# Kernel optimization log

Hardware: AMD Instinct MI355X
Metric: run time of the kernel (lower is better)

Reference implementation:

```python
import math
import jax
import jax.numpy as jnp
from jax import lax


D_MODEL = 2048
BATCH = 2
SEQ = 16384
DEPTH = 2

GRID_W = 64
CTX_LEN = 256
N_EVEN = (DEPTH + 1) // 2
N_ODD = DEPTH // 2
NORM_EPS = 1e-6
DIFF_HEADS = 8
DIFF_QK_DIM = 64
DIFF_V_DIM = 2 * DIFF_QK_DIM
DIFF_SCALE = DIFF_QK_DIM ** -0.5
A_WIDTH = DIFF_HEADS * DIFF_V_DIM
Q_COLS = DIFF_HEADS * 2 * DIFF_QK_DIM
ROPE_THETA = 10000.0
ROPE_AXIS_DIM = DIFF_QK_DIM // 2
Q_BLOCK = 128
SUBLN_EPS = 1e-5
SGU_GROUPS = 8
SGU_CHUNK = 128
SGU_CH = 128
B_WIDTH = SGU_GROUPS * SGU_CH
LN_EPS = 1e-5
EVEN_SPLITS = (Q_COLS, 2 * Q_COLS, 2 * Q_COLS + A_WIDTH, 2 * Q_COLS + A_WIDTH + B_WIDTH)
EVEN_IN = 2 * Q_COLS + A_WIDTH + 2 * B_WIDTH
EVEN_OUT = A_WIDTH + B_WIDTH
HYENA_ORDER = 2
HYENA_WIDTH = D_MODEL
SHORT_CONV = 3
FILTER_EMB = 33
FILTER_BANDS = (FILTER_EMB - 1) // 2
FILTER_HIDDEN = 64
DECAY_TARGET = 1e-2
FAST_DECAY_PCT = 0.3
SLOW_DECAY_PCT = 1.5
MAX_DECAY = math.log(DECAY_TARGET) / FAST_DECAY_PCT
MIN_DECAY = math.log(DECAY_TARGET) / SLOW_DECAY_PCT
D_FF = ((8 * D_MODEL + 3 * 256 - 1) // (3 * 256)) * 256


def rms_norm(x, g, eps=NORM_EPS):
    x32 = x.astype(jnp.float32)
    y = x32 * lax.rsqrt(jnp.mean(x32 * x32, axis=-1, keepdims=True) + eps)
    return (y * g.astype(jnp.float32)).astype(x.dtype)


def layer_norm(x, g, b, eps=LN_EPS):
    x32 = x.astype(jnp.float32)
    mu = jnp.mean(x32, axis=-1, keepdims=True)
    var = jnp.mean(jnp.square(x32 - mu), axis=-1, keepdims=True)
    y = (x32 - mu) * lax.rsqrt(var + eps)
    return (y * g.astype(jnp.float32) + b.astype(jnp.float32)).astype(x.dtype)


def adaln(cond, w, b):
    m = jax.nn.silu(cond) @ w + b
    parts = jnp.split(m, 6, axis=-1)
    if m.ndim == 2:
        parts = [p[:, None, :] for p in parts]
    return parts


def modulate(h, shift, scale):
    return h * (1.0 + scale) + shift


def swiglu(h, w_gate, w_up, w_down):
    return (jax.nn.silu(h @ w_gate) * (h @ w_up)) @ w_down


def axial_rope_tables(n_tokens):
    rows = n_tokens // GRID_W
    row = jnp.repeat(jnp.arange(rows), GRID_W).astype(jnp.float32)
    col = jnp.tile(jnp.arange(GRID_W), rows).astype(jnp.float32)
    inv = 1.0 / (ROPE_THETA ** (jnp.arange(0, ROPE_AXIS_DIM, 2, dtype=jnp.float32) / ROPE_AXIS_DIM))
    ang_r = row[:, None] * inv
    ang_c = col[:, None] * inv
    return (jnp.cos(ang_r), jnp.sin(ang_r), jnp.cos(ang_c), jnp.sin(ang_c))


def _rotate(x, cos, sin):
    x1, x2 = jnp.split(x, 2, axis=-1)
    return jnp.concatenate([x1 * cos - x2 * sin, x2 * cos + x1 * sin], axis=-1)


def apply_axial_rope(x, tables):
    cr, sr, cc, sc = [t[None, :, None, None, :].astype(x.dtype) for t in tables]
    xr, xc = x[..., :ROPE_AXIS_DIM], x[..., ROPE_AXIS_DIM:]
    return jnp.concatenate([_rotate(xr, cr, sr), _rotate(xc, cc, sc)], axis=-1)


def diff_attend(q, k, v, lam):
    s = jnp.einsum('bqhmd,bkhmd->bhmqk', q, k).astype(jnp.float32) * DIFF_SCALE
    p = jax.nn.softmax(s, axis=-1)
    w = (p[:, :, 0] - lam * p[:, :, 1]).astype(v.dtype)
    return jnp.einsum('bhqk,bkhe->bqhe', w, v)


def diff_attention_blocked(q, k, v, lam):
    b, s = q.shape[0], q.shape[1]
    nblk = s // Q_BLOCK
    qb = q.reshape(b, nblk, Q_BLOCK, DIFF_HEADS, 2, DIFF_QK_DIM).swapaxes(0, 1)
    ob = lax.map(lambda qq: diff_attend(qq, k, v, lam), qb)
    return ob.swapaxes(0, 1).reshape(b, s, DIFF_HEADS, DIFF_V_DIM)


def diff_post(o, subln_g, lam_init):
    b, l = o.shape[0], o.shape[1]
    o = rms_norm(o, subln_g, eps=SUBLN_EPS) * (1.0 - lam_init)
    return o.reshape(b, l, A_WIDTH)


def spatial_gating(u, vg, norm_g, norm_b, w_s, b_s):
    b, l = u.shape[0], u.shape[1]
    n = l // SGU_CHUNK
    vv = layer_norm(vg.reshape(b, n, SGU_CHUNK, SGU_GROUPS, SGU_CH), norm_g, norm_b)
    mixed = jnp.einsum('gpq,bnqgc->bnpgc', w_s, vv) + b_s.T[:, :, None]
    return u * mixed.reshape(b, l, B_WIDTH)


def even_mixer(h_ctx, h_lat, w_in, w_out, lam_params, subln_g, sgu_norm_g, sgu_norm_b, sgu_w, sgu_b, layer_idx, need_ctx):
    lam_init = 0.8 - 0.6 * math.exp(-0.3 * layer_idx)
    lp = lam_params.astype(jnp.float32)
    lam = jnp.exp(jnp.sum(lp[0] * lp[1])) - jnp.exp(jnp.sum(lp[2] * lp[3])) + lam_init
    b, s = h_lat.shape[0], h_lat.shape[1]
    n_ctx = h_ctx.shape[1]
    q_l, k_l, v_l, u_l, g_l = jnp.split(h_lat @ w_in, EVEN_SPLITS, axis=-1)
    rope = axial_rope_tables(s)
    q_l = apply_axial_rope(q_l.reshape(b, s, DIFF_HEADS, 2, DIFF_QK_DIM), rope)
    k_l = apply_axial_rope(k_l.reshape(b, s, DIFF_HEADS, 2, DIFF_QK_DIM), rope)
    v_l = v_l.reshape(b, s, DIFF_HEADS, DIFF_V_DIM)
    if need_ctx:
        q_c, k_c, v_c, u_c, g_c = jnp.split(h_ctx @ w_in, EVEN_SPLITS, axis=-1)
    else:
        k_c, v_c = jnp.split(h_ctx @ w_in[:, Q_COLS:2 * Q_COLS + A_WIDTH], [Q_COLS], axis=-1)
    k_c = k_c.reshape(b, n_ctx, DIFF_HEADS, 2, DIFF_QK_DIM)
    v_c = v_c.reshape(b, n_ctx, DIFF_HEADS, DIFF_V_DIM)
    k_all = jnp.concatenate([k_c, k_l], axis=1)
    v_all = jnp.concatenate([v_c, v_l], axis=1)
    a_l = diff_post(diff_attention_blocked(q_l, k_all, v_all, lam), subln_g, lam_init)
    s_l = spatial_gating(jax.nn.gelu(u_l), jax.nn.gelu(g_l), sgu_norm_g, sgu_norm_b, sgu_w, sgu_b)
    y_lat = jnp.concatenate([a_l, s_l], axis=-1) @ w_out
    y_ctx = None
    if need_ctx:
        q_c = q_c.reshape(b, n_ctx, DIFF_HEADS, 2, DIFF_QK_DIM)
        a_c = diff_post(diff_attend(q_c, k_c, v_c, lam), subln_g, lam_init)
        s_c = spatial_gating(jax.nn.gelu(u_c), jax.nn.gelu(g_c), sgu_norm_g, sgu_norm_b, sgu_w, sgu_b)
        y_ctx = jnp.concatenate([a_c, s_c], axis=-1) @ w_out
    return y_ctx, y_lat


def short_conv(z, w, b):
    l = z.shape[1]
    half = SHORT_CONV // 2
    zp = jnp.pad(z, ((0, 0), (half, half), (0, 0)))
    y = b
    for j in range(SHORT_CONV):
        y = y + zp[:, j:j + l] * w[j]
    return y


def hyena_filters(l, w1, b1, w2, b2, w3, b3, freq, w4):
    f32 = jnp.float32
    t = jnp.linspace(0.0, 1.0, l, dtype=f32)[:, None]
    w = 2.0 * math.pi * jnp.arange(l, dtype=f32)[:, None] / l
    f = jnp.linspace(1e-4, FILTER_BANDS - 1, FILTER_BANDS, dtype=f32)[None, :]
    feats = jnp.concatenate([t, jnp.cos(f * w), -jnp.sin(f * w)], axis=-1)
    fr = freq.astype(f32)
    h = jnp.sin(fr[0] * (feats @ w1.astype(f32) + b1.astype(f32)))
    h = jnp.sin(fr[1] * (h @ w2.astype(f32) + b2.astype(f32)))
    h = jnp.sin(fr[2] * (h @ w3.astype(f32) + b3.astype(f32)))
    h = (h @ w4.astype(f32)).reshape(l, HYENA_ORDER, 2, HYENA_WIDTH)
    deltas = jnp.abs(jnp.linspace(MIN_DECAY, MAX_DECAY, HYENA_WIDTH, dtype=f32))
    h = h * jnp.exp(-t * deltas)[:, None, None, :]
    fwd, bwd = h[:, :, 0], h[:, :, 1]
    k2 = jnp.concatenate([fwd, jnp.zeros((1, HYENA_ORDER, HYENA_WIDTH), f32), bwd[1:][::-1]], axis=0)
    k2 = k2 / jnp.sum(jnp.abs(k2), axis=0, keepdims=True)
    return jnp.fft.rfft(k2, axis=0)


def fft_conv(z, kf):
    l = z.shape[1]
    zf = jnp.fft.rfft(z.astype(jnp.float32), n=2 * l, axis=1)
    y = jnp.fft.irfft(zf * kf[None], n=2 * l, axis=1)[:, :l]
    return y.astype(z.dtype)


def hyena_mixer(h, w_in, conv_w, conv_b, fw1, fb1, fw2, fb2, fw3, fb3, ffreq, fw4, fbias, w_out):
    l = h.shape[1]
    v, x1, x2 = jnp.split(short_conv(h @ w_in, conv_w, conv_b), 3, axis=-1)
    kf = hyena_filters(l, fw1, fb1, fw2, fb2, fw3, fb3, ffreq, fw4)
    y = v
    for n, gate in enumerate((x1, x2)):
        y = gate * (fft_conv(y, kf[:, n]) + y * fbias[n])
    return y @ w_out


def setup_inputs(seed: int = 0) -> dict:
    key = jax.random.key(seed)
    ks = iter(jax.random.split(key, 40))
    f32 = jnp.float32

    def nrm(shape, scale):
        return jax.random.normal(next(ks), shape, f32) * scale

    D = D_MODEL
    return {
        'x': nrm((BATCH, SEQ, D), 1.0),
        'c': nrm((BATCH, D), 1.0),
        'ctx': nrm((BATCH, CTX_LEN, D), 1.0),
        'c_ctx': nrm((D,), 1.0),
        'ada_w': nrm((DEPTH, D, 6 * D), 0.5 * D ** -0.5),
        'ada_b': nrm((DEPTH, 6 * D), 0.01),
        'norm1': 1.0 + nrm((DEPTH, D), 0.02),
        'norm2': 1.0 + nrm((DEPTH, D), 0.02),
        'ffn_w_gate': nrm((DEPTH, D, D_FF), D ** -0.5),
        'ffn_w_up': nrm((DEPTH, D, D_FF), D ** -0.5),
        'ffn_w_down': nrm((DEPTH, D_FF, D), D_FF ** -0.5),
        'e_w_in': nrm((N_EVEN, D, EVEN_IN), D ** -0.5),
        'e_w_out': nrm((N_EVEN, EVEN_OUT, D), EVEN_OUT ** -0.5),
        'e_lambda': nrm((N_EVEN, 4, DIFF_QK_DIM), 0.1),
        'e_subln': 1.0 + nrm((N_EVEN, DIFF_V_DIM), 0.02),
        'e_sgu_norm_g': 1.0 + nrm((N_EVEN, SGU_GROUPS, SGU_CH), 0.02),
        'e_sgu_norm_b': nrm((N_EVEN, SGU_GROUPS, SGU_CH), 0.02),
        'e_sgu_w': nrm((N_EVEN, SGU_GROUPS, SGU_CHUNK, SGU_CHUNK), SGU_CHUNK ** -0.5),
        'e_sgu_b': 1.0 + nrm((N_EVEN, SGU_GROUPS, SGU_CHUNK), 0.02),
        'o_w_in': nrm((N_ODD, D, 3 * HYENA_WIDTH), D ** -0.5),
        'o_conv_w': nrm((N_ODD, SHORT_CONV, 3 * HYENA_WIDTH), SHORT_CONV ** -0.5),
        'o_conv_b': nrm((N_ODD, 3 * HYENA_WIDTH), 0.02),
        'o_filt_w1': nrm((N_ODD, FILTER_EMB, FILTER_HIDDEN), FILTER_EMB ** -0.5),
        'o_filt_b1': nrm((N_ODD, FILTER_HIDDEN), 0.02),
        'o_filt_w2': nrm((N_ODD, FILTER_HIDDEN, FILTER_HIDDEN), FILTER_HIDDEN ** -0.5),
        'o_filt_b2': nrm((N_ODD, FILTER_HIDDEN), 0.02),
        'o_filt_w3': nrm((N_ODD, FILTER_HIDDEN, FILTER_HIDDEN), FILTER_HIDDEN ** -0.5),
        'o_filt_b3': nrm((N_ODD, FILTER_HIDDEN), 0.02),
        'o_filt_freq': 1.0 + nrm((N_ODD, 3, FILTER_HIDDEN), 0.02),
        'o_filt_w4': nrm((N_ODD, FILTER_HIDDEN, HYENA_ORDER * 2 * HYENA_WIDTH), FILTER_HIDDEN ** -0.5),
        'o_filt_bias': nrm((N_ODD, HYENA_ORDER, HYENA_WIDTH), 0.5),
        'o_w_out': nrm((N_ODD, HYENA_WIDTH, D), HYENA_WIDTH ** -0.5),
        'final_norm': 1.0 + nrm((D,), 0.02),
# ... rest of the reference not shown
```

## Files before the change

kernel.hip:

```cpp
#include <hip/hip_runtime.h>
#include <hip/hip_cooperative_groups.h>
#include <cstdio>
#include <cstdint>
namespace cg = cooperative_groups;
#ifndef N_LAUNCH_MODE
#define N_LAUNCH_MODE 1
#endif
constexpr int DM = 2048, SEQ = 16384, NB = 2, MLAT = NB * SEQ  , NCTX = 256, MCTX = NB * NCTX  , MALL = MLAT + MCTX  ;
constexpr int DFF = 5632, EVEN_IN = 5120, HY_IN = 6144;
constexpr float MIN_DECAY_F = -3.0701134573253945f, MAX_DECAY_F = -15.350567286626973f;
__device__ __forceinline__ int opaque_tid() { int t = threadIdx.x; asm volatile("" : "+v"(t)); return t; }
namespace pg8 {
#define PG8_LAS __attribute__((address_space(3)))
typedef unsigned short bf16_t;
typedef short bf16x8 __attribute__((ext_vector_type(8)));
typedef float f32x4 __attribute__((ext_vector_type(4)));
typedef unsigned u32x4 __attribute__((ext_vector_type(4)));
constexpr int BM = 256, BK = 64, HALF = 128, HTB = HALF * BK * 2  , STAGE_BYTES = 8 * HTB, NXCD = 8, WGM = 8;

__host__ __device__ __forceinline__ int lds_byte(int r, int c) { const int st = (r >> 4) * 2 + (c >> 5), rr = r & 15, cc = c & 31, ob = rr * 64 + cc * 2; return st * 1024 + (ob ^ (((ob >> 9) & 1) << 5)); }
__host__ __device__ __forceinline__ void stage_rc(int b, int& R, int& C) { const int st = b / 1024, sb = b % 1024, swz = sb ^ (((sb >> 9) & 1) << 5); R = (st >> 1) * 16 + swz / 64; C = (st & 1) * 32 + (swz % 64) / 2; }
__host__ __device__ __forceinline__ int perm32(int rho) { const int n = rho >> 4, i = rho & 15; return 8 * (i >> 2) + 4 * n + (i & 3); }

struct Unit { int pm, pn; };
// ... 434 lines not shown
}
__device__ __forceinline__ void final_norm_rows(const LArgs& a) {
    const int tid = opaque_tid(), lane = tid & 63, wid = tid >> 6, gw = blockIdx.x * NWAVES + wid, NGW = gridDim.x * NWAVES;
    const float* nw = a.in(I_FNORM);
    f32x4 cs[8];
#pragma unroll
    for (int j = 0; j < 8; ++j) cs[j] = *(const f32x4*)(nw + 4 * lane + 256 * j);
    for (int chunk = gw; chunk < MLAT / 16; chunk += NGW) {
#pragma unroll 2
        for (int r = 0; r < 16; ++r) {
            const int row = chunk * 16 + r; const float* src = (const float*)(a.ws + WS_X) + (size_t)row * DM; f32x4 v[8]; float ss = 0.f;
#pragma unroll
            for (int j = 0; j < 8; ++j) { v[j] = *(const f32x4*)(src + 4 * lane + 256 * j); ss += (v[j].x * v[j].x + v[j].y * v[j].y) + (v[j].z * v[j].z + v[j].w * v[j].w); }
            const float rn = 1.f / sqrtf(wave_sum(ss) * (1.f / DM) + 1e-6f);
#pragma unroll
            for (int j = 0; j < 8; ++j) { const int col = 4 * lane + 256 * j; *(f32x4*)(a.out + (size_t)row * DM + col) = v[j] * rn * cs[j]; }
        }
    }
}

__device__ __forceinline__ void attn_phase(const LArgs& a, LAS unsigned char* lds) {
    const int tid = opaque_tid(), lane = tid & 63, wid = tid >> 6, pr = wid >> 1, mp = wid & 1, r32 = lane & 31, hi = lane >> 5;
    const bf16* Qg = (const bf16*)(a.ws + WS_Q); const bf16* Kg = (const bf16*)(a.ws + WS_K); const bf16* Vt = (const bf16*)(a.ws + WS_VT);
    bf16* act = (bf16*)(a.ws + WS_H);
    float lam;
    { const float* lp = a.in(I_ELAM); const float v = wave_sum(lp[lane] * lp[64 + lane]), w = wave_sum(lp[128 + lane] * lp[192 + lane]); lam = __expf(v) - __expf(w) + 0.2f; }
    constexpr int KROW = 272, VROW = 144, KBUF = 64 * KROW, VBUF = 128 * VROW, NT = 260;
    const int xaddr = (lane ^ 32) << 2;
    const int kappa = (r32 & 16) | ((r32 & 4) << 1) | ((r32 & 8) >> 1) | (r32 & 3);
    const int krow_t = tid >> 4, kch = tid & 15, vrow_t = tid >> 3, vch = tid & 7;
    const float* subln = a.in(I_ESUBLN);
    for (int u = blockIdx.x; u < 2048; u += gridDim.x) {
        const int bh = u >> 7, qb = u & 127, b = bh >> 3, h = bh & 7;
        const bf16* Qp = Qg + (size_t)(b * SEQ + qb * 128 + pr * 32 + r32) * 1024 + h * 128 + mp * 64 + hi * 8;
        bf16x8 qf[4];
#pragma unroll
        for (int ks = 0; ks < 4; ++ks) qf[ks] = *(const bf16x8*)(Qp + ks * 16);
        f32x16 o[4];
#pragma unroll
        for (int d = 0; d < 4; ++d)
#pragma unroll
            for (int r = 0; r < 16; ++r) o[d][r] = 0.f;
        float mrun = -1e30f, lrun = 0.f;
        const bf16* kgp = Kg + (size_t)krow_t * 1024 + h * 128 + kch * 8;
        const bf16* vgp = Vt + (size_t)(h * 128 + vrow_t) * MALL + vch * 8;
        u32x4 kreg[2], vreg[2];
#define ATT_LOAD(j) do { const int kb0_ = (j) < 4 ? b * NCTX + (j) * 64 : MCTX + b * SEQ + ((j) - 4) * 64; \
            kreg[0] = *(const u32x4*)(kgp + (size_t)kb0_ * 1024); kreg[1] = *(const u32x4*)(kgp + (size_t)(kb0_ + 32) * 1024); \
            vreg[0] = *(const u32x4*)(vgp + kb0_); vreg[1] = *(const u32x4*)(vgp + (size_t)64 * MALL + kb0_); } while (0)
#define ATT_STORE(kbuf, vbuf) do { LAS unsigned char* kb_ = lds + (kbuf) * KBUF; LAS unsigned char* vb_ = lds + 2 * KBUF + (vbuf) * VBUF; \
            *(LAS u32x4*)(kb_ + krow_t * KROW + kch * 16) = kreg[0]; *(LAS u32x4*)(kb_ + (krow_t + 32) * KROW + kch * 16) = kreg[1]; \
            *(LAS u32x4*)(vb_ + vrow_t * VROW + vch * 16) = vreg[0]; *(LAS u32x4*)(vb_ + (vrow_t + 64) * VROW + vch * 16) = vreg[1]; } while (0)
#define ATT_VRD(DST, vb_, kstep) do { _Pragma("unroll") for (int d = 0; d < 4; ++d) DST[d] = *(const LAS bf16x8*)((vb_) + (32 * d + r32) * VROW + (kstep) * 32 + hi * 16); } while (0)
#define ATT_VMM(SRC, kstep) do { const bf16x8 pf = __builtin_bit_cast(bf16x8, pw[kstep]); _Pragma("unroll") for (int d = 0; d < 4; ++d) o[d] = __builtin_amdgcn_mfma_f32_32x32x16_bf16(SRC[d], pf, o[d], 0, 0, 0); } while (0)
#define ATT_PV_PRE(vbuf) do { const LAS unsigned char* vb_ = lds + 2 * KBUF + (vbuf) * VBUF; ATT_VRD(vfa, vb_, 0); __builtin_amdgcn_sched_barrier(0); } while (0)
#define ATT_PV(vbuf, PRE) do { const LAS unsigned char* vb_ = lds + 2 * KBUF + (vbuf) * VBUF; \
            if (!(PRE)) ATT_VRD(vfa, vb_, 0); \
            ATT_VRD(vfb, vb_, 1); __builtin_amdgcn_sched_barrier(0); ATT_VMM(vfa, 0); __builtin_amdgcn_sched_barrier(0); \
            ATT_VRD(vfa, vb_, 2); __builtin_amdgcn_sched_barrier(0); ATT_VMM(vfb, 1); __builtin_amdgcn_sched_barrier(0); \
            ATT_VRD(vfb, vb_, 3); __builtin_amdgcn_sched_barrier(0); ATT_VMM(vfa, 2); __builtin_amdgcn_sched_barrier(0); \
            ATT_VMM(vfb, 3); } while (0)
        const bool late = wid >= 4;
        u32x4 pw[4]; bf16x8 vfa[4], vfb[4];
#pragma unroll
        for (int i = 0; i < 4; ++i) pw[i] = (u32x4){0u, 0u, 0u, 0u};
        ATT_LOAD(0); ATT_STORE(0, 0); __syncthreads();
        int vprev = 2, vcur = 0, vnext = 1;
        for (int j = 0; j < NT; ++j) {
            const int cur = j & 1;
            if (j + 1 < NT) ATT_LOAD(j + 1);
            if (late && j > 0) ATT_PV(vprev, 0);
            const LAS unsigned char* kb_ = lds + cur * KBUF;
            f32x16 s[2];
#pragma unroll
            for (int kb = 0; kb < 2; ++kb) {
#pragma unroll
                for (int r = 0; r < 16; ++r) s[kb][r] = 0.f;
#pragma unroll
                for (int ks = 0; ks < 4; ++ks) { const bf16x8 kf = *(const LAS bf16x8*)(kb_ + (32 * kb + kappa) * KROW + mp * 128 + ks * 32 + hi * 16);
                    s[kb] = __builtin_amdgcn_mfma_f32_32x32x16_bf16(kf, qf[ks], s[kb], 0, 0, 0); }
            }
            if (!late) ATT_PV_PRE(vcur);
            float mx = s[0][0];
#pragma unroll
            for (int r = 1; r < 16; ++r) mx = fmaxf(mx, s[0][r]);
#pragma unroll
            for (int r = 0; r < 16; ++r) mx = fmaxf(mx, s[1][r]);
            mx = fmaxf(mx, xor32_get(mx, xaddr));
            const float mnew = fmaxf(mrun, mx);
            if (__any(mnew > mrun)) {
                const float alpha = __builtin_amdgcn_exp2f(mrun - mnew); lrun *= alpha;
#pragma unroll
                for (int d = 0; d < 4; ++d)
#pragma unroll
                    for (int r = 0; r < 16; ++r) o[d][r] *= alpha;
                mrun = mnew;
            }
            float psum = 0.f;
#pragma unroll
            for (int kb = 0; kb < 2; ++kb)
#pragma unroll
                for (int r = 0; r < 16; ++r) { const float pv = __builtin_amdgcn_exp2f(s[kb][r] - mrun); s[kb][r] = pv; psum += pv; }
            lrun += psum;
#pragma unroll
            for (int kb = 0; kb < 2; ++kb)
#pragma unroll
                for (int g = 0; g < 2; ++g) {
                    u32x4 w4; w4.x = pg8::cvt_pk_bf16(s[kb][8 * g + 0], s[kb][8 * g + 1]); w4.y = pg8::cvt_pk_bf16(s[kb][8 * g + 2], s[kb][8 * g + 3]);
                    w4.z = pg8::cvt_pk_bf16(s[kb][8 * g + 4], s[kb][8 * g + 5]); w4.w = pg8::cvt_pk_bf16(s[kb][8 * g + 6], s[kb][8 * g + 7]);
                    pw[2 * kb + g] = w4;
                }
            if (!late) ATT_PV(vcur, 1);
            if (j + 1 < NT) ATT_STORE(cur ^ 1, vnext);
            __syncthreads();
            { const int t_ = vprev; vprev = vcur; vcur = vnext; vnext = t_; }
        }
        if (late) ATT_PV(vprev, 0);
        __syncthreads();
#undef ATT_LOAD
#undef ATT_STORE
#undef ATT_PV
#undef ATT_PV_PRE
#undef ATT_VRD
#undef ATT_VMM
        const float ltot = lrun + xor32_get(lrun, xaddr); const float inv = 1.f / ltot;
        LAS float* xch = (LAS float*)lds + pr * 4096;
        if (mp == 1) { const float f = inv * lam;
#pragma unroll
            for (int d = 0; d < 4; ++d)
#pragma unroll
                for (int r = 0; r < 16; ++r) xch[(d * 16 + r) * 64 + lane] = o[d][r] * f; }
        __syncthreads();
        if (mp == 0) {
            float ss = 0.f;
#pragma unroll
            for (int d = 0; d < 4; ++d)
#pragma unroll
                for (int r = 0; r < 16; ++r) { const float dv = o[d][r] * inv - xch[(d * 16 + r) * 64 + lane]; o[d][r] = dv; ss += dv * dv; }
            ss += xor32_get(ss, xaddr);
            const float rn = (1.f / sqrtf(ss * (1.f / 128.f) + 1e-5f)) * 0.8f;
            bf16* orow = act + (size_t)(b * SEQ + qb * 128 + pr * 32 + r32) * DM + h * 128;
#pragma unroll
            for (int d = 0; d < 4; ++d)
#pragma unroll
                for (int j4 = 0; j4 < 4; ++j4) { const int dv0 = 32 * d + 8 * j4 + 4 * hi; const f32x4 g = *(const f32x4*)(subln + dv0);
                    u32x2 w; w.x = pk2(o[d][4 * j4 + 0] * rn * g.x, o[d][4 * j4 + 1] * rn * g.y); w.y = pk2(o[d][4 * j4 + 2] * rn * g.z, o[d][4 * j4 + 3] * rn * g.w);
                    *(u32x2*)(orow + dv0) = w; }
        }
        __syncthreads();
    }
}

__device__ __forceinline__ void sgu_phase(const LArgs& a, LAS unsigned char* lds) {
    const int tid = opaque_tid(), lane = tid & 63, wid = tid >> 6;
    LAS float* Ws = (LAS float*)lds; LAS float* VV = Ws + 128 * 128;
    const bf16* Ug = (const bf16*)(a.ws + WS_U); const bf16* Gg = (const bf16*)(a.ws + WS_G); bf16* act = (bf16*)(a.ws + WS_H);
    for (int u = blockIdx.x; u < 2048; u += gridDim.x) {
        const int g = u & 7, row0 = (u >> 3) * 128;
        const f32x4* wsrc = (const f32x4*)(a.in(I_ESW) + (size_t)g * 16384);
#pragma unroll
        for (int i = 0; i < 8; ++i) ((LAS f32x4*)Ws)[tid + NTHR * i] = wsrc[tid + NTHR * i];
        const float ng0 = a.in(I_ESNG)[g * 128 + 2 * lane], ng1 = a.in(I_ESNG)[g * 128 + 2 * lane + 1], nb0 = a.in(I_ESNB)[g * 128 + 2 * lane], nb1 = a.in(I_ESNB)[g * 128 + 2 * lane + 1];
#pragma unroll
        for (int rr = 0; rr < 16; ++rr) {
            const int r = wid * 16 + rr; const unsigned pk = *(const unsigned*)(Gg + (size_t)(row0 + r) * 1024 + g * 128 + 2 * lane);
            const float x0 = bf2f(pk & 0xffffu), x1 = bf2f(pk >> 16);
            const float mean = wave_sum(x0 + x1) * (1.f / 128.f); const float d0 = x0 - mean, d1 = x1 - mean;
            const float rstd = 1.f / sqrtf(wave_sum(d0 * d0 + d1 * d1) * (1.f / 128.f) + 1e-5f);
            *(LAS f32x2*)(VV + r * 128 + 2 * lane) = (f32x2){d0 * rstd * ng0 + nb0, d1 * rstd * ng1 + nb1};
        }
        __syncthreads();
        const int c0 = 4 * (tid & 31), p0 = 8 * (tid >> 5);
        f32x4 acc[8];
#pragma unroll
        for (int i = 0; i < 8; ++i) acc[i] = (f32x4){0.f, 0.f, 0.f, 0.f};
        for (int q = 0; q < 128; q += 4) {
            f32x4 v[4];
#pragma unroll
            for (int qq = 0; qq < 4; ++qq) v[qq] = *(const LAS f32x4*)(VV + (q + qq) * 128 + c0);
#pragma unroll
            for (int i = 0; i < 8; ++i) { const f32x4 w = *(const LAS f32x4*)(Ws + (p0 + i) * 128 + q); acc[i] += v[0] * w.x + v[1] * w.y + v[2] * w.z + v[3] * w.w; }
        }
#pragma unroll
        for (int i = 0; i < 8; ++i) {
            const int p = p0 + i; const float bs = a.in(I_ESB)[g * 128 + p];
            const u32x2 uu = *(const u32x2*)(Ug + (size_t)(row0 + p) * 1024 + g * 128 + c0);
            const f32x4 o = (f32x4){bf2f(uu.x & 0xffffu), bf2f(uu.x >> 16), bf2f(uu.y & 0xffffu), bf2f(uu.y >> 16)} * (acc[i] + bs);
            u32x2 w; w.x = pk2(o.x, o.y); w.y = pk2(o.z, o.w);
            *(u32x2*)(act + (size_t)(row0 + p) * DM + 1024 + g * 128 + c0) = w;
        }
        __syncthreads();
    }
}

__device__ __forceinline__ void bfly_fwd(f32x2& x0, f32x2& x1, f32x2& x2, f32x2& x3, const f32x2 w1) {
    const f32x2 w2 = cmul(w1, w1);
    const f32x2 y0 = x0 + x2, y1 = x1 + x3, y2 = cmul(x0 - x2, w1), t = cmul(x1 - x3, w1); const f32x2 y3 = {t.y, -t.x};
    x0 = y0 + y1; x1 = cmul(y0 - y1, w2); x2 = y2 + y3; x3 = cmul(y2 - y3, w2);
}
__device__ __forceinline__ void bfly_inv(f32x2& x0, f32x2& x1, f32x2& x2, f32x2& x3, const f32x2 w2) {
    const f32x2 w = cmul(w2, w2);
    const f32x2 t1 = cmul(x1, w), t3 = cmul(x3, w);
    const f32x2 y0 = x0 + t1, y1 = x0 - t1, y2 = x2 + t3, y3 = x2 - t3;
    const f32x2 u2 = cmul(y2, w2), u3 = cmul(y3, w2); const f32x2 u3i = {-u3.y, u3.x};
    x0 = y0 + u2; x1 = y1 + u3i; x2 = y0 - u2; x3 = y1 - u3i;
}
__device__ __forceinline__ void fft_fwd(LAS f32x2* X, int tid) {
    const f32x2 R1 = {0.92387953251128674f, -0.38268343236508977f}, R2 = {0.70710678118654752f, -0.70710678118654752f}, R3 = {0.38268343236508977f, -0.92387953251128674f};
    for (int lgb = 10; lgb >= 2; lgb -= 4) {
        const int h = 1 << lgb; const float inv16h = 1.f / (float)(16 * h);
#pragma unroll 2
        for (int G = tid; G < 1024; G += NTHR) {
            const int j = G & (h - 1), base = ((G >> lgb) << (lgb + 4)) + j;
            f32x2 x[4][4];
#pragma unroll
            for (int a = 0; a < 4; ++a)
#pragma unroll
                for (int bb = 0; bb < 4; ++bb) x[a][bb] = X[base + a * 4 * h + bb * h];
            const float rev = (float)j * inv16h; const f32x2 wb = {__builtin_amdgcn_cosf(rev), -__builtin_amdgcn_sinf(rev)};
            bfly_fwd(x[0][0], x[1][0], x[2][0], x[3][0], wb);
            bfly_fwd(x[0][1], x[1][1], x[2][1], x[3][1], cmul(wb, R1));
            bfly_fwd(x[0][2], x[1][2], x[2][2], x[3][2], cmul(wb, R2));
            bfly_fwd(x[0][3], x[1][3], x[2][3], x[3][3], cmul(wb, R3));
            const f32x2 wb2 = cmul(wb, wb), wl = cmul(wb2, wb2);
#pragma unroll
            for (int a = 0; a < 4; ++a) bfly_fwd(x[a][0], x[a][1], x[a][2], x[a][3], wl);
#pragma unroll
            for (int a = 0; a < 4; ++a)
#pragma unroll
                for (int bb = 0; bb < 4; ++bb) X[base + a * 4 * h + bb * h] = x[a][bb];
        }
        __syncthreads();
    }
#pragma unroll 4
    for (int q = tid; q < 4096; q += NTHR) {
        const int i0 = 4 * q; f32x2 x0 = X[i0], x1 = X[i0 + 1], x2 = X[i0 + 2], x3 = X[i0 + 3];
        bfly_fwd(x0, x1, x2, x3, (f32x2){1.f, 0.f});
        X[i0] = x0; X[i0 + 1] = x1; X[i0 + 2] = x2; X[i0 + 3] = x3;
    }
    __syncthreads();
}
__device__ __forceinline__ void fft_inv(LAS f32x2* X, int tid) {
    const f32x2 R1 = {0.92387953251128674f, 0.38268343236508977f}, R2 = {0.70710678118654752f, 0.70710678118654752f}, R3 = {0.38268343236508977f, 0.92387953251128674f};
    for (int lga = 0; lga <= 8; lga += 4) {
        const int h = 1 << lga; const float inv16h = 1.f / (float)(16 * h);
#pragma unroll 2
        for (int G = tid; G < 1024; G += NTHR) {
            const int j = G & (h - 1), base = ((G >> lga) << (lga + 4)) + j;
            f32x2 x[4][4];
#pragma unroll
            for (int a = 0; a < 4; ++a)
#pragma unroll
                for (int bb = 0; bb < 4; ++bb) x[a][bb] = X[base + a * 4 * h + bb * h];
            const float rev = (float)j * inv16h; const f32x2 wb = {__builtin_amdgcn_cosf(rev), __builtin_amdgcn_sinf(rev)};
            const f32x2 wb2 = cmul(wb, wb), wl = cmul(wb2, wb2);
#pragma unroll
            for (int a = 0; a < 4; ++a) bfly_inv(x[a][0], x[a][1], x[a][2], x[a][3], wl);
            bfly_inv(x[0][0], x[1][0], x[2][0], x[3][0], wb);
            bfly_inv(x[0][1], x[1][1], x[2][1], x[3][1], cmul(wb, R1));
            bfly_inv(x[0][2], x[1][2], x[2][2], x[3][2], cmul(wb, R2));
            bfly_inv(x[0][3], x[1][3], x[2][3], x[3][3], cmul(wb, R3));
#pragma unroll
            for (int a = 0; a < 4; ++a)
#pragma unroll
                for (int bb = 0; bb < 4; ++bb) X[base + a * 4 * h + bb * h] = x[a][bb];
        }
        __syncthreads();
    }
#pragma unroll 4
    for (int q = tid; q < 4096; q += NTHR) {
        f32x2 x0 = X[q], x1 = X[q + 4096], x2 = X[q + 8192], x3 = X[q + 12288];
        const float rev = (float)q * (1.f / 16384.f);
        bfly_inv(x0, x1, x2, x3, (f32x2){__builtin_amdgcn_cosf(rev), __builtin_amdgcn_sinf(rev)});
        X[q] = x0; X[q + 4096] = x1; X[q + 8192] = x2; X[q + 12288] = x3;
    }
    __syncthreads();
}
__device__ __forceinline__ void pointwise_filter(const LAS f32x2* X, f32x4* Hs, float scale, int tid) {
#pragma unroll 2
    for (int s = tid; s < 8192; s += NTHR) {
        if (s == 0) { const f32x2 A = X[0], Cm = X[1]; Hs[0] = (f32x4){(A.x + A.y) * scale, (A.x - A.y) * scale, Cm.x * scale, -Cm.y * scale}; }
        else {
            const int i1 = 2 * s, i2 = i1 ^ ((1 << (31 - __clz(i1))) - 1); const int p = (int)(__brev((unsigned)i1) >> 18);
            const f32x2 A = X[i1], B = X[i2];
            const f32x2 E = {0.5f * (A.x + B.x), 0.5f * (A.y - B.y)}; const f32x2 Dm = {A.x - B.x, A.y + B.y}; const f32x2 O = {0.5f * Dm.y, -0.5f * Dm.x};
            const float rev = (float)p * (1.f / 32768.f); const float c = __builtin_amdgcn_cosf(rev), sn = __builtin_amdgcn_sinf(rev);
            const f32x2 WO = cmul((f32x2){c, -sn}, O);
            Hs[s] = (f32x4){(E.x + WO.x) * scale, (E.y + WO.y) * scale, (E.x - WO.x) * scale, -(E.y - WO.y) * scale};
        }
    }
    __syncthreads();
}
__device__ __forceinline__ void pointwise_data(LAS f32x2* X, const f32x4* Hs, int tid) {
#pragma unroll 4
    for (int s = tid; s < 8192; s += NTHR) {
        const f32x4 hh = Hs[s];
        if (s == 0) {
            const f32x2 A = X[0]; const float Y0 = (A.x + A.y) * hh.x, YM = (A.x - A.y) * hh.y; X[0] = (f32x2){0.5f * (Y0 + YM), 0.5f * (Y0 - YM)};
            const f32x2 Cm = X[1]; const f32x2 Y = cmul((f32x2){Cm.x, -Cm.y}, (f32x2){hh.z, hh.w}); X[1] = (f32x2){Y.x, -Y.y};
        } else {
            const int i1 = 2 * s, i2 = i1 ^ ((1 << (31 - __clz(i1))) - 1); const int p = (int)(__brev((unsigned)i1) >> 18);
            const f32x2 A = X[i1], B = X[i2];
            const f32x2 E = {0.5f * (A.x + B.x), 0.5f * (A.y - B.y)}; const f32x2 Dm = {A.x - B.x, A.y + B.y}; const f32x2 O = {0.5f * Dm.y, -0.5f * Dm.x};
            const float rev = (float)p * (1.f / 32768.f); const float c = __builtin_amdgcn_cosf(rev), sn = __builtin_amdgcn_sinf(rev);
            const f32x2 WO = cmul((f32x2){c, -sn}, O);
            const f32x2 Xk = E + WO; const f32x2 Xk2 = {E.x - WO.x, -(E.y - WO.y)};
            const f32x2 Yk = cmul(Xk, (f32x2){hh.x, hh.y}), Yk2 = cmul(Xk2, (f32x2){hh.z, hh.w});
            const f32x2 Ye = {0.5f * (Yk.x + Yk2.x), 0.5f * (Yk.y - Yk2.y)}; const f32x2 Dd = {Yk.x - Yk2.x, Yk.y + Yk2.y};
            const f32x2 Yo = cmul((f32x2){0.5f * c, 0.5f * sn}, Dd);
            X[i1] = (f32x2){Ye.x - Yo.y, Ye.y + Yo.x}; X[i2] = (f32x2){Ye.x + Yo.y, Yo.x - Ye.y};
        }
    }
    __syncthreads();
}
__device__ __forceinline__ void h8_to_f(const u32x4 raw, float* e) {
#pragma unroll
    for (int i = 0; i < 4; ++i) { const unsigned w = raw[i];
        e[2 * i] = (float)__builtin_bit_cast(_Float16, (unsigned short)(w & 0xffffu)); e[2 * i + 1] = (float)__builtin_bit_cast(_Float16, (unsigned short)(w >> 16)); }
}
struct Z10 { u32x4 raw; _Float16 zm, zp; };
__device__ __forceinline__ Z10 sconv8_load(const _Float16* z, int t0) {
    Z10 r; r.raw = *(const u32x4*)(z + t0); r.zm = z[t0 > 0 ? t0 - 1 : 0]; r.zp = z[t0 + 8 < SEQ ? t0 + 8 : SEQ - 1]; return r;
}
__device__ __forceinline__ void sconv8_calc(const Z10& r, int t0, float w0, float w1, float w2, float bias, float* y) {
    float e[10]; e[0] = t0 > 0 ? (float)r.zm : 0.f; e[9] = (t0 + 8 < SEQ) ? (float)r.zp : 0.f; h8_to_f(r.raw, e + 1);
#pragma unroll
    for (int i = 0; i < 8; ++i) y[i] = bias + w0 * e[i] + w1 * e[i + 1] + w2 * e[i + 2];
}
constexpr size_t HY_WG_BYTES = 262144 + 65536;
__device__ __forceinline__ void hyena_phase(const LArgs& a, LAS unsigned char* lds) {
    const int tid0 = opaque_tid(), lane = tid0 & 63, wid = tid0 >> 6;
    LAS f32x2* X = (LAS f32x2*)lds; LAS float* red = (LAS float*)(lds + 131072);
    const _Float16* ZT = (const _Float16*)(a.ws + WS_OV); const _Float16* KT = (const _Float16*)a.out;
    bf16* YT = (bf16*)(a.ws + WS_H);
    f32x4* Hs = (f32x4*)(a.ws + WS_HYSCR + (size_t)blockIdx.x * HY_WG_BYTES); f32x4* Ys = Hs + 16384;
    const float* cw = a.in(I_OCW); const float* cb = a.in(I_OCB);
    for (int c = blockIdx.x; c < 2048; c += gridDim.x) {
        int tid = tid0; asm volatile("" : "+v"(tid));
        const float dkc = -__builtin_fabsf(MIN_DECAY_F + (float)c * ((MAX_DECAY_F - MIN_DECAY_F) / 2047.f)) * (1.4426950408889634f / 16383.f);
        for (int n = 0; n < 2; ++n) {
            const _Float16* fw = KT + (size_t)(n * 4096 + c) * SEQ; const _Float16* bw = KT + (size_t)(n * 4096 + 2048 + c) * SEQ;
            float l1 = 0.f;
// ... 282 lines not shown
```

Before: 12.83 ms.

## Run SGU token-mixing matmul on bf16 MFMA instead of fp32 FMA

Result: no change. 12.63 ms (-1.6%).

```diff
diff --git a/kernel.hip b/kernel.hip
--- a/kernel.hip
+++ b/kernel.hip
@@ -610,14 +610,16 @@
 }
 
 __device__ __forceinline__ void sgu_phase(const LArgs& a, LAS unsigned char* lds) {
-    const int tid = opaque_tid(), lane = tid & 63, wid = tid >> 6;
-    LAS float* Ws = (LAS float*)lds; LAS float* VV = Ws + 128 * 128;
+    const int tid = opaque_tid(), lane = tid & 63, wid = tid >> 6, r32 = lane & 31, hi = lane >> 5;
+    constexpr int ROWB = 272;
+    LAS unsigned char* WsB = lds; LAS unsigned char* VVt = lds + 128 * ROWB;
     const bf16* Ug = (const bf16*)(a.ws + WS_U); const bf16* Gg = (const bf16*)(a.ws + WS_G); bf16* act = (bf16*)(a.ws + WS_H);
     for (int u = blockIdx.x; u < 2048; u += gridDim.x) {
         const int g = u & 7, row0 = (u >> 3) * 128;
         const f32x4* wsrc = (const f32x4*)(a.in(I_ESW) + (size_t)g * 16384);
 #pragma unroll
-        for (int i = 0; i < 8; ++i) ((LAS f32x4*)Ws)[tid + NTHR * i] = wsrc[tid + NTHR * i];
+        for (int i = 0; i < 8; ++i) { const int idx = tid + NTHR * i; const f32x4 w = wsrc[idx]; const int pr_ = idx >> 5, q4 = (idx & 31) * 4;
+            u32x2 pk; pk.x = pk2(w.x, w.y); pk.y = pk2(w.z, w.w); *(LAS u32x2*)(WsB + pr_ * ROWB + q4 * 2) = pk; }
         const float ng0 = a.in(I_ESNG)[g * 128 + 2 * lane], ng1 = a.in(I_ESNG)[g * 128 + 2 * lane + 1], nb0 = a.in(I_ESNB)[g * 128 + 2 * lane], nb1 = a.in(I_ESNB)[g * 128 + 2 * lane + 1];
 #pragma unroll
         for (int rr = 0; rr < 16; ++rr) {
@@ -625,27 +627,33 @@
             const float x0 = bf2f(pk & 0xffffu), x1 = bf2f(pk >> 16);
             const float mean = wave_sum(x0 + x1) * (1.f / 128.f); const float d0 = x0 - mean, d1 = x1 - mean;
             const float rstd = 1.f / sqrtf(wave_sum(d0 * d0 + d1 * d1) * (1.f / 128.f) + 1e-5f);
-            *(LAS f32x2*)(VV + r * 128 + 2 * lane) = (f32x2){d0 * rstd * ng0 + nb0, d1 * rstd * ng1 + nb1};
+            *(LAS bf16*)(VVt + (2 * lane) * ROWB + r * 2) = (bf16)f2bf(d0 * rstd * ng0 + nb0); *(LAS bf16*)(VVt + (2 * lane + 1) * ROWB + r * 2) = (bf16)f2bf(d1 * rstd * ng1 + nb1);
         }
         __syncthreads();
-        const int c0 = 4 * (tid & 31), p0 = 8 * (tid >> 5);
-        f32x4 acc[8];
-#pragma unroll
-        for (int i = 0; i < 8; ++i) acc[i] = (f32x4){0.f, 0.f, 0.f, 0.f};
-        for (int q = 0; q < 128; q += 4) {
-            f32x4 v[4];
-#pragma unroll
-            for (int qq = 0; qq < 4; ++qq) v[qq] = *(const LAS f32x4*)(VV + (q + qq) * 128 + c0);
-#pragma unroll
-            for (int i = 0; i < 8; ++i) { const f32x4 w = *(const LAS f32x4*)(Ws + (p0 + i) * 128 + q); acc[i] += v[0] * w.x + v[1] * w.y + v[2] * w.z + v[3] * w.w; }
-        }
-#pragma unroll
-        for (int i = 0; i < 8; ++i) {
-            const int p = p0 + i; const float bs = a.in(I_ESB)[g * 128 + p];
-            const u32x2 uu = *(const u32x2*)(Ug + (size_t)(row0 + p) * 1024 + g * 128 + c0);
-            const f32x4 o = (f32x4){bf2f(uu.x & 0xffffu), bf2f(uu.x >> 16), bf2f(uu.y & 0xffffu), bf2f(uu.y >> 16)} * (acc[i] + bs);
-            u32x2 w; w.x = pk2(o.x, o.y); w.y = pk2(o.z, o.w);
-            *(u32x2*)(act + (size_t)(row0 + p) * DM + 1024 + g * 128 + c0) = w;
+        const int cblk = wid >> 1;
+        f32x16 acc[2];
+#pragma unroll
+        for (int i = 0; i < 2; ++i)
+#pragma unroll
+            for (int r = 0; r < 16; ++r) acc[i][r] = 0.f;
+#pragma unroll
+        for (int ks = 0; ks < 8; ++ks) {
+            const bf16x8 af = *(const LAS bf16x8*)(VVt + (32 * cblk + r32) * ROWB + ks * 32 + hi * 16);
+#pragma unroll
+            for (int i = 0; i < 2; ++i) { const int pblk = (wid & 1) * 2 + i; const bf16x8 bfr = *(const LAS bf16x8*)(WsB + (32 * pblk + r32) * ROWB + ks * 32 + hi * 16);
+                acc[i] = __builtin_amdgcn_mfma_f32_32x32x16_bf16(af, bfr, acc[i], 0, 0, 0); }
+        }
+#pragma unroll
+        for (int i = 0; i < 2; ++i) {
+            const int p = 32 * ((wid & 1) * 2 + i) + r32; const float bs = a.in(I_ESB)[g * 128 + p];
+            const bf16* up = Ug + (size_t)(row0 + p) * 1024 + g * 128 + 32 * cblk + 4 * hi; bf16* op = act + (size_t)(row0 + p) * DM + 1024 + g * 128 + 32 * cblk + 4 * hi;
+#pragma unroll
+            for (int j4 = 0; j4 < 4; ++j4) {
+                const u32x2 uu = *(const u32x2*)(up + 8 * j4);
+                const f32x4 mix = {acc[i][4 * j4 + 0] + bs, acc[i][4 * j4 + 1] + bs, acc[i][4 * j4 + 2] + bs, acc[i][4 * j4 + 3] + bs};
+                const f32x4 o = (f32x4){bf2f(uu.x & 0xffffu), bf2f(uu.x >> 16), bf2f(uu.y & 0xffffu), bf2f(uu.y >> 16)} * mix;
+                u32x2 w; w.x = pk2(o.x, o.y); w.y = pk2(o.z, o.w); *(u32x2*)(op + 8 * j4) = w;
+            }
         }
         __syncthreads();
     }
```
